# Performance work log

Hardware: AMD Instinct MI355X
Metric: run time of the kernel (lower is better)

## Reference

```python
"""One layer of a hybrid diffusion / flow-matching backbone over latent tokens, with the context as an un-noised prefix.

Inputs:  x (BATCH, SEQ, D_MODEL) noisy latent tokens (flattened GRID_W-wide grid),
         c (BATCH, D_MODEL) conditioning vector, ctx (BATCH, CTX_LEN, D_MODEL) context tokens,
         c_ctx (D_MODEL,) learned modulation vector for context tokens, plus per-layer weights.
Output:  (BATCH, SEQ, D_MODEL) final-RMSNormed latent stream.

Per layer: adaLN(c) -> RMSNorm -> one combined input projection -> parallel branches
[A: 2-D neighbourhood attention (learned 2-D relative position bias) over the latent grid plus all context keys;
 B: chunked spatial-gating MLP with a full 128x128 position-mixing matrix per channel group]
-> per-branch projection to D_MODEL -> per-channel sigmoid-gated sum -> output projection -> gated residual;
then adaLN -> RMSNorm -> PEER product-key single-neuron expert FFN -> gated residual. Final RMSNorm.
"""
import jax, jax.numpy as jnp
from jax import lax

D_MODEL = 1024
BATCH = 16
SEQ = 2048
DEPTH = 1

CTX_LEN = 256
GRID_W = 64
NA_HEADS = 8
HEAD_DIM = 64
NA_WIDTH = NA_HEADS * HEAD_DIM
NA_WIN_ROWS = 8
NA_WIN_COLS = 16
GM_GROUPS = 8
GM_CHUNK = 128
GM_WIDTH = D_MODEL // 2
GM_GROUP_DIM = GM_WIDTH // GM_GROUPS
PEER_HEADS = 8
PEER_N_KEYS = 128
PEER_EXPERTS = PEER_N_KEYS * PEER_N_KEYS
PEER_TOPK = 16
PEER_QDIM = 256
PEER_HALF = PEER_QDIM // 2
PEER_BLOCK = 128
ADA_CHUNKS = 6
EPS = 1e-6
NEG_INF = -1e30
IN_SPLITS = (NA_WIDTH, 2 * NA_WIDTH, 3 * NA_WIDTH, 3 * NA_WIDTH + GM_WIDTH,
             3 * NA_WIDTH + 2 * GM_WIDTH, 3 * NA_WIDTH + 2 * GM_WIDTH + D_MODEL)
IN_COLS = 3 * NA_WIDTH + 2 * GM_WIDTH + 2 * D_MODEL


def rmsnorm(x, g):
    xf = x.astype(jnp.float32)
    y = xf * lax.rsqrt(jnp.mean(xf * xf, axis=-1, keepdims=True) + EPS)
    return (y * g.astype(jnp.float32)).astype(x.dtype)


def layernorm(x, g):
    xf = x.astype(jnp.float32)
    xc = xf - jnp.mean(xf, axis=-1, keepdims=True)
    y = xc * lax.rsqrt(jnp.mean(xc * xc, axis=-1, keepdims=True) + EPS)
    return (y * g.astype(jnp.float32)).astype(x.dtype)


def modulate(h, shift, scale):
    return h * (1 + scale) + shift


def heads(z):
    return z.reshape(z.shape[:-1] + (NA_HEADS, HEAD_DIM))


def neighborhood_attention(q, k, v, k_ctx, v_ctx, rpb):
    """q,k,v: (B, S, H, Dh) latent; k_ctx, v_ctx: (B, C, H, Dh); rpb: (H, 2*NA_WIN_ROWS-1, 2*NA_WIN_COLS-1).
    Each latent query attends, in one softmax, to its clamped kh x NA_WIN_COLS grid window
    (with relative position bias) and to all context keys (no bias). Returns (B, S, NA_WIDTH)."""
    B, S = q.shape[0], q.shape[1]
    rows = S // GRID_W
    kh = min(NA_WIN_ROWS, rows)
    band = kh * GRID_W
    scale = HEAD_DIM ** -0.5
    qg = q.reshape(B, rows, GRID_W, NA_HEADS, HEAD_DIM)
    kg = k.reshape(B, rows, GRID_W, NA_HEADS, HEAD_DIM)
    vg = v.reshape(B, rows, GRID_W, NA_HEADS, HEAD_DIM)
    col = jnp.arange(GRID_W)
    col_start = jnp.clip(col - NA_WIN_COLS // 2, 0, GRID_W - NA_WIN_COLS)
    col_in = (col[None, :] >= col_start[:, None]) & (col[None, :] < col_start[:, None] + NA_WIN_COLS)
    band_mask = jnp.broadcast_to(col_in[:, None, :], (GRID_W, kh, GRID_W)).reshape(GRID_W, band)
    dc_idx = jnp.clip(col[None, :] - col[:, None] + NA_WIN_COLS - 1, 0, 2 * NA_WIN_COLS - 2)

    def row_step(r):
        rs = jnp.clip(r - NA_WIN_ROWS // 2, 0, rows - kh)
        q_r = lax.dynamic_index_in_dim(qg, r, axis=1, keepdims=False)
        k_b = lax.dynamic_slice_in_dim(kg, rs, kh, axis=1).reshape(B, band, NA_HEADS, HEAD_DIM)
        v_b = lax.dynamic_slice_in_dim(vg, rs, kh, axis=1).reshape(B, band, NA_HEADS, HEAD_DIM)
        dr_idx = rs + jnp.arange(kh) - r + NA_WIN_ROWS - 1
        bias = rpb[:, dr_idx][:, :, dc_idx]
        bias = bias.transpose(0, 2, 1, 3).reshape(NA_HEADS, GRID_W, band).astype(jnp.float32)
        s_loc = jnp.einsum('bqhd,bkhd->bhqk', q_r, k_b).astype(jnp.float32) * scale + bias
        s_loc = jnp.where(band_mask, s_loc, NEG_INF)
        s_ctx = jnp.einsum('bqhd,bchd->bhqc', q_r, k_ctx).astype(jnp.float32) * scale
        p = jax.nn.softmax(jnp.concatenate([s_loc, s_ctx], axis=-1), axis=-1).astype(v.dtype)
        return (jnp.einsum('bhqk,bkhd->bqhd', p[..., :band], v_b)
                + jnp.einsum('bhqc,bchd->bqhd', p[..., band:], v_ctx))

    o = lax.map(row_step, jnp.arange(rows))
    return jnp.moveaxis(o, 0, 1).reshape(B, S, NA_WIDTH)


def context_attention(q, k, v):
    """Context queries attend to all context keys (no position). (B, C, H, Dh) -> (B, C, NA_WIDTH)."""
    s = jnp.einsum('bqhd,bkhd->bhqk', q, k).astype(jnp.float32) * (HEAD_DIM ** -0.5)
    p = jax.nn.softmax(s, axis=-1).astype(v.dtype)
    o = jnp.einsum('bhqk,bkhd->bqhd', p, v)
    return o.reshape(o.shape[0], o.shape[1], NA_WIDTH)


def spatial_gating(gu, gv, ln_g, ws, bs):
    """gMLP spatial gating unit over chunks of GM_CHUNK positions: u * (W_s norm(v) + b),
    one full (bidirectional) W_s per channel group. gu, gv: (B, L, GM_WIDTH)."""
    B, L, _ = gv.shape
    n = L // GM_CHUNK
    u = jax.nn.gelu(gu)
    vn = layernorm(jax.nn.gelu(gv), ln_g)
    vg = vn.reshape(B, n, GM_CHUNK, GM_GROUPS, GM_GROUP_DIM)
    mixed = jnp.einsum('gpq,bnqgd->bnpgd', ws, vg) + bs.T[:, :, None]
    return u * mixed.reshape(B, L, GM_WIDTH)


def merge_branches(y_a, y_b, ga, gb, w_pa, w_pb, w_out):
    m = jax.nn.sigmoid(ga) * (y_a @ w_pa) + jax.nn.sigmoid(gb) * (y_b @ w_pb)
    return m @ w_out


def peer_ffn(h, wq, sub_keys, expert_u, expert_v):
    """PEER: per head, product-key retrieval of PEER_TOPK single-neuron experts out of PEER_N_KEYS^2;
    output = sum_heads sum_e g_e * gelu(u_e . x) * v_e. h: (B, L, D)."""
    B, L, D = h.shape
    blocks = h.reshape(B * L // PEER_BLOCK, PEER_BLOCK, D)

    def block(xb):
        q = (xb @ wq).reshape(PEER_BLOCK, PEER_HEADS, 2, PEER_HALF)
        s = jnp.einsum('thpd,hpkd->thpk', q, sub_keys).astype(jnp.float32)
        s_top, i_top = lax.top_k(s, PEER_TOPK)
        cand_s = (s_top[:, :, 0, :, None] + s_top[:, :, 1, None, :]).reshape(PEER_BLOCK, PEER_HEADS, PEER_TOPK * PEER_TOPK)
        cand_i = (i_top[:, :, 0, :, None] * PEER_N_KEYS + i_top[:, :, 1, None, :]).reshape(PEER_BLOCK, PEER_HEADS, PEER_TOPK * PEER_TOPK)
        best_s, best_pos = lax.top_k(cand_s, PEER_TOPK)
        experts = jnp.take_along_axis(cand_i, best_pos, axis=-1)
        g = jax.nn.softmax(best_s, axis=-1)
        act = jax.nn.gelu(jnp.einsum('thkd,td->thk', expert_u[experts], xb).astype(jnp.float32))
        wgt = (g * act).astype(xb.dtype)
        return jnp.einsum('thk,thkd->td', wgt, expert_v[experts])

    return lax.map(block, blocks).reshape(B, L, D)


def setup_inputs(seed: int = 0) -> dict:
    key = jax.random.key(seed)
    ks = jax.random.split(key, 21)
    nrm = jax.random.normal
    return {
        'x': nrm(ks[0], (BATCH, SEQ, D_MODEL), jnp.float32),
        'c': nrm(ks[1], (BATCH, D_MODEL), jnp.float32),
        'ctx': nrm(ks[2], (BATCH, CTX_LEN, D_MODEL), jnp.float32),
        'c_ctx': nrm(ks[3], (D_MODEL,), jnp.float32),
        'ada_w': nrm(ks[4], (DEPTH, D_MODEL, ADA_CHUNKS * D_MODEL), jnp.float32) * (0.3 * D_MODEL ** -0.5),
        'ada_b': nrm(ks[5], (DEPTH, ADA_CHUNKS * D_MODEL), jnp.float32) * 0.02,
        'norm1_g': 1.0 + 0.01 * nrm(ks[6], (DEPTH, D_MODEL), jnp.float32),
        'norm2_g': 1.0 + 0.01 * nrm(ks[7], (DEPTH, D_MODEL), jnp.float32),
        'w_in': nrm(ks[8], (DEPTH, D_MODEL, IN_COLS), jnp.float32) * D_MODEL ** -0.5,
        'na_rpb': nrm(ks[9], (DEPTH, NA_HEADS, 2 * NA_WIN_ROWS - 1, 2 * NA_WIN_COLS - 1), jnp.float32) * 0.1,
        'gm_ln_g': 1.0 + 0.01 * nrm(ks[10], (DEPTH, GM_WIDTH), jnp.float32),
        'gm_ws': nrm(ks[11], (DEPTH, GM_GROUPS, GM_CHUNK, GM_CHUNK), jnp.float32) * GM_CHUNK ** -0.5,
        'gm_bs': 1.0 + 0.02 * nrm(ks[12], (DEPTH, GM_GROUPS, GM_CHUNK), jnp.float32),
        'w_proj_a': nrm(ks[13], (DEPTH, NA_WIDTH, D_MODEL), jnp.float32) * NA_WIDTH ** -0.5,
        'w_proj_b': nrm(ks[14], (DEPTH, GM_WIDTH, D_MODEL), jnp.float32) * GM_WIDTH ** -0.5,
        'w_out': nrm(ks[15], (DEPTH, D_MODEL, D_MODEL), jnp.float32) * D_MODEL ** -0.5,
        'peer_wq': nrm(ks[16], (DEPTH, D_MODEL, PEER_HEADS * PEER_QDIM), jnp.float32) * D_MODEL ** -0.5,
        'peer_keys': nrm(ks[17], (DEPTH, PEER_HEADS, 2, PEER_N_KEYS, PEER_HALF), jnp.float32) * PEER_HALF ** -0.5,
        'peer_u': nrm(ks[18], (DEPTH, PEER_EXPERTS, D_MODEL), jnp.float32) * D_MODEL ** -0.5,
        'peer_v': nrm(ks[19], (DEPTH, PEER_EXPERTS, D_MODEL), jnp.float32) * 0.5,
        'final_g': 1.0 + 0.01 * nrm(ks[20], (D_MODEL,), jnp.float32),
    }


def reference(x, c, ctx, c_ctx, ada_w, ada_b, norm1_g, norm2_g, w_in, na_rpb, gm_ln_g, gm_ws, gm_bs,
              w_proj_a, w_proj_b, w_out, peer_wq, peer_keys, peer_u, peer_v, final_g):
    for layer in range(DEPTH):
        last = layer == DEPTH - 1
        sh1, sc1, g1, sh2, sc2, g2 = jnp.split(
            (jax.nn.silu(c) @ ada_w[layer] + ada_b[layer])[:, None, :], ADA_CHUNKS, axis=-1)
        csh1, csc1, cg1, csh2, csc2, cg2 = jnp.split(
            jax.nn.silu(c_ctx) @ ada_w[layer] + ada_b[layer], ADA_CHUNKS, axis=-1)
        w = w_in[layer]
        h = modulate(rmsnorm(x, norm1_g[layer]), sh1, sc1)
        hc = modulate(rmsnorm(ctx, norm1_g[layer]), csh1, csc1)
        q, k, v, gu, gv, ga, gb = jnp.split(h @ w, IN_SPLITS, axis=-1)
        if last:
            k_c, v_c = jnp.split(hc @ w[:, NA_WIDTH:3 * NA_WIDTH], 2, axis=-1)
        else:
            qc, k_c, v_c, guc, gvc, gac, gbc = jnp.split(hc @ w, IN_SPLITS, axis=-1)
        y_a = neighborhood_attention(heads(q), heads(k), heads(v), heads(k_c), heads(v_c), na_rpb[layer])
        y_b = spatial_gating(gu, gv, gm_ln_g[layer], gm_ws[layer], gm_bs[layer])
        x = x + g1 * merge_branches(y_a, y_b, ga, gb, w_proj_a[layer], w_proj_b[layer], w_out[layer])
        h2 = modulate(rmsnorm(x, norm2_g[layer]), sh2, sc2)
        x = x + g2 * peer_ffn(h2, peer_wq[layer], peer_keys[layer], peer_u[layer], peer_v[layer])
        if not last:
            yc_a = context_attention(heads(qc), heads(k_c), heads(v_c))
            yc_b = spatial_gating(guc, gvc, gm_ln_g[layer], gm_ws[layer], gm_bs[layer])
            ctx = ctx + cg1 * merge_branches(yc_a, yc_b, gac, gbc, w_proj_a[layer], w_proj_b[layer], w_out[layer])
            hc2 = modulate(rmsnorm(ctx, norm2_g[layer]), csh2, csc2)
            ctx = ctx + cg2 * peer_ffn(hc2, peer_wq[layer], peer_keys[layer], peer_u[layer], peer_v[layer])
    return rmsnorm(x, final_g)
```

## Files before the change

kernel.hip:

```cpp
#include <hip/hip_runtime.h>
#include <hip/hip_cooperative_groups.h>
#include <cstdio>
namespace cg = cooperative_groups;

#define LAS __attribute__((address_space(3)))
typedef _Float16 h16;
typedef _Float16 h16x2 __attribute__((ext_vector_type(2)));
typedef _Float16 h16x4 __attribute__((ext_vector_type(4)));
typedef _Float16 h16x8 __attribute__((ext_vector_type(8)));
typedef float f32x4 __attribute__((ext_vector_type(4)));
typedef float f32x2 __attribute__((ext_vector_type(2)));
typedef int i32x4 __attribute__((ext_vector_type(4)));
typedef int i32x2 __attribute__((ext_vector_type(2)));

constexpr int NTOK = 32768, DM = 1024, NCTXT = 4096, INC = 4608, SEQ = 2048, CTXL = 256;
constexpr int LDS_BYTES = 144 * 1024;
#ifndef REP_SEL
#define REP_SEL 1
#endif
#ifndef REP_GATH
#define REP_GATH 1
#endif
#ifndef REP_P3
#define REP_P3 1
#endif

constexpr size_t al256(size_t x) { return (x + 255) & ~(size_t)255; }
constexpr size_t OFF_WINT = 0;
constexpr size_t OFF_WPAT = OFF_WINT + (size_t)INC * DM * 2;
constexpr size_t OFF_WPBT = OFF_WPAT + (size_t)1024 * 512 * 2;
constexpr size_t OFF_WOUTT = OFF_WPBT + (size_t)1024 * 512 * 2;
constexpr size_t OFF_WQT = OFF_WOUTT + (size_t)1024 * 1024 * 2;
constexpr size_t OFF_BD = OFF_WQT + (size_t)2048 * 1024 * 2;
constexpr size_t OFF_U16 = OFF_BD + (size_t)2048 * 256 * 2;
constexpr size_t OFF_V16 = OFF_U16 + (size_t)16384 * 1024 * 2;
constexpr size_t OFF_WS16 = OFF_V16 + (size_t)16384 * 1024 * 2;
constexpr size_t OFF_MODP = OFF_WS16 + (size_t)8 * 128 * 128 * 2;
constexpr size_t OFF_MOD = OFF_MODP + (size_t)16 * 17 * 6144 * 4;
constexpr size_t OFF_R1 = al256(OFF_MOD + (size_t)17 * 6144 * 4);
constexpr size_t OFF_QB = OFF_R1 + (size_t)NTOK * DM * 2;
constexpr size_t OFF_KB = OFF_QB + (size_t)NTOK * 512 * 2;
constexpr size_t OFF_VT = OFF_KB + (size_t)NTOK * 512 * 2;
constexpr size_t OFF_GUV = OFF_VT + (size_t)NTOK * 512 * 2;
constexpr size_t OFF_GATES = OFF_GUV + (size_t)NTOK * 1024 * 2;
constexpr size_t OFF_MM = OFF_GATES + (size_t)NTOK * 2048 * 2;
constexpr size_t OFF_BAR = OFF_MM + (size_t)NTOK * DM * 2;
constexpr size_t WS_END = OFF_BAR + 256;
constexpr size_t OFF_U8 = OFF_U16;
constexpr size_t OFF_USC = OFF_U16 + (size_t)16384 * 1024;
constexpr size_t OFF_V8 = OFF_V16;
constexpr size_t OFF_VSC = OFF_V16 + (size_t)16384 * 1024;
constexpr size_t OFF_M1 = OFF_QB;
constexpr size_t OFF_SC16 = OFF_QB;
constexpr size_t OFF_Q16 = OFF_GATES;
constexpr size_t OFF_HC = OFF_MM;
constexpr size_t OFF_KC = OFF_HC + (size_t)NCTXT * DM * 2;
constexpr size_t OFF_VCT = OFF_KC + (size_t)NCTXT * 512 * 2;
static_assert(OFF_M1 + (size_t)NTOK * DM * 4 <= OFF_GATES, "m1 alias");
static_assert(WS_END <= (size_t)512 * 1024 * 1024, "workspace");

struct Params {
    const float* in[21];
    float* out;
    unsigned char* ws;
};
enum { I_X = 0, I_C, I_CTX, I_CCTX, I_ADAW, I_ADAB, I_N1G, I_N2G, I_WIN, I_RPB, I_LNG, I_GMWS, I_GMBS, I_WPA, I_WPB, I_WOUT, I_WQ, I_KEYS, I_PU, I_PV, I_FG };

__device__ __forceinline__ int launder(int x) { asm volatile("" : "+v"(x)); return x; }
__device__ __forceinline__ int fresh_tid() { int t = threadIdx.x; asm volatile("" : "+v"(t)); return t; }

__device__ __forceinline__ float sigmoidf_(float x) { return __builtin_amdgcn_rcpf(1.0f + __expf(-x)); }
__device__ __forceinline__ float gelu_tanh(float x) {
    const float t = 0.7978845608028654f * (x + 0.044715f * x * x * x);
    return x * __builtin_amdgcn_rcpf(1.0f + __expf(-2.0f * t));
}
__device__ __forceinline__ float silu_(float x) { return x * __builtin_amdgcn_rcpf(1.0f + __expf(-x)); }
__device__ __forceinline__ float wave_sum(float v) {
#pragma unroll
    for (int o = 32; o > 0; o >>= 1) v += __shfl_xor(v, o);
    return v;
}
__device__ __forceinline__ h16x8 pack8(f32x4 a, f32x4 b) {
    h16x8 o;
    o[0] = (h16)a[0]; o[1] = (h16)a[1]; o[2] = (h16)a[2]; o[3] = (h16)a[3];
    o[4] = (h16)b[0]; o[5] = (h16)b[1]; o[6] = (h16)b[2]; o[7] = (h16)b[3];
    return o;
}


__device__ __forceinline__ void grid_bar(unsigned* ctr, unsigned& epoch, unsigned nblk) {
    __syncthreads();
    epoch += 1u;
    if (threadIdx.x == 0) {
        __builtin_amdgcn_fence(__ATOMIC_RELEASE, "agent");
        asm volatile("s_waitcnt vmcnt(0)" ::: "memory");
        __hip_atomic_fetch_add(ctr, 1u, __ATOMIC_RELAXED, __HIP_MEMORY_SCOPE_AGENT);
        const unsigned target = epoch * nblk;
        unsigned spins = 0;
        while (__hip_atomic_load(ctr, __ATOMIC_RELAXED, __HIP_MEMORY_SCOPE_AGENT) < target) { __builtin_amdgcn_s_sleep(2); if (++spins > (1u << 24)) break; }
        __builtin_amdgcn_fence(__ATOMIC_ACQUIRE, "agent");
        asm volatile("s_waitcnt vmcnt(0)" ::: "memory");
    }
    __syncthreads();
}

namespace pg8 {
constexpr int BM = 256, BK = 64, HALF = 128, HTB = HALF * BK * 2, STAGE_BYTES = 8 * HTB, NXCD = 8, WGM = 8;
__device__ __forceinline__ int lds_byte(int r, int c) { const int st = (r >> 4) * 2 + (c >> 5), rr = r & 15, cc = c & 31, ob = rr * 64 + cc * 2; return st * 1024 + (ob ^ (((ob >> 9) & 1) << 5)); }
__device__ __forceinline__ void stage_rc(int b, int& R, int& C) { const int st = b / 1024, sb = b % 1024, swz = sb ^ (((sb >> 9) & 1) << 5); R = (st >> 1) * 16 + swz / 64; C = (st & 1) * 32 + (swz % 64) / 2; }
__device__ __forceinline__ int perm32(int rho) { const int n = rho >> 4, i = rho & 15; return 8 * (i >> 2) + 4 * n + (i & 3); }

struct Unit { int pm, pn; };
struct Gemm { const void* A; const void* Bt; int lda, ldb, M, N, K, a_pn_bytes; };

struct StaticOrder {
    int nM, nN, nwg, G, c;
    __device__ void init(int M, int N, int G_, int c_) { nM = M / BM; nN = N / BM; nwg = nM * nN; G = G_; c = c_; }
    __device__ bool next(int i, Unit& u) const {
        const long L = (long)i * G + c; if (L >= nwg) return false;
        int wgid = (int)L; { const int q = nwg / NXCD, r = nwg % NXCD, xcd = wgid % NXCD, off = wgid / NXCD; wgid = (xcd < r ? xcd * (q + 1) : r * (q + 1) + (xcd - r) * q) + off; }
        const int nig = WGM * nN, gid = wgid / nig, fm = gid * WGM, gsz = (nM - fm) < WGM ? (nM - fm) : WGM;
        u.pm = fm + ((wgid % nig) % gsz); u.pn = (wgid % nig) / gsz; return true;
    }
};

template <class Epi>
__device__ __forceinline__ void gemm_phase(LAS unsigned char* lds, const Gemm g, const StaticOrder& S, const Epi& E) {
    const int tid = fresh_tid(), wid = __builtin_amdgcn_readfirstlane(tid >> 6), lane = tid & 63, wr = wid >> 2, wc = wid & 3, fr = lane & 15, fq = lane >> 4;
    const int K = g.K, nt = K / BK;
    unsigned voffA[2], voffB[2];
#pragma unroll
    for (int i = 0; i < 2; ++i) { int R, C; stage_rc(tid * 16 + i * 8192, R, C); const int Rb = (R & ~31) + perm32(R & 31);
// ... 216 lines not shown
    __device__ __forceinline__ void operator()(const AccT& acc, const pg8::Unit& u, int wr, int wc, int fr, int fq) const {
        const int row0 = u.pm * 256 + wr * 64 + fr, col0 = u.pn * 256 + wc * 32 + 8 * fq;
#pragma unroll
        for (int ai = 0; ai < 2; ++ai)
#pragma unroll
            for (int m = 0; m < 4; ++m) {
                const int row = row0 + ai * 128 + m * 16;
#pragma unroll
                for (int bj = 0; bj < 2; ++bj) {
                    const int col = col0 + bj * 128;
                    const h16x8 gt = *(const h16x8*)(gates + (size_t)row * 2048 + 1024 + col);
                    const h16x8 mi = *(const h16x8*)(m1 + (size_t)row * 1024 + col);
                    f32x4 p0 = (f32x4){(float)mi[0], (float)mi[1], (float)mi[2], (float)mi[3]}, p1 = (f32x4){(float)mi[4], (float)mi[5], (float)mi[6], (float)mi[7]};
                    const f32x4 v0 = acc[ai][bj][m][0], v1 = acc[ai][bj][m][1];
#pragma unroll
                    for (int i = 0; i < 4; ++i) { p0[i] += v0[i] * (float)gt[i]; p1[i] += v1[i] * (float)gt[4 + i]; }
                    *(h16x8*)(mm + (size_t)row * 1024 + col) = pack8(p0, p1);
                }
            }
    }
};
struct EpiX1 {
    const float* x; const float* mod; float* x1;
    __device__ __forceinline__ void operator()(const AccT& acc, const pg8::Unit& u, int wr, int wc, int fr, int fq) const {
        const int row0 = u.pm * 256 + wr * 64 + fr, col0 = u.pn * 256 + wc * 32 + 8 * fq;
        const int b = (u.pm * 256) >> 11;
#pragma unroll
        for (int bj = 0; bj < 2; ++bj) {
            const int col = col0 + bj * 128;
            const float* gp = mod + (size_t)b * 6144 + 2 * 1024 + col;
            const f32x4 g0 = *(const f32x4*)gp, g1 = *(const f32x4*)(gp + 4);
#pragma unroll
            for (int ai = 0; ai < 2; ++ai)
#pragma unroll
                for (int m = 0; m < 4; ++m) {
                    const int row = row0 + ai * 128 + m * 16;
                    const float* xi = x + (size_t)row * 1024 + col;
                    const f32x4 x0 = *(const f32x4*)xi, x1v = *(const f32x4*)(xi + 4);
                    float* o = x1 + (size_t)row * 1024 + col;
                    *(f32x4*)o = x0 + g0 * acc[ai][bj][m][0]; *(f32x4*)(o + 4) = x1v + g1 * acc[ai][bj][m][1];
                }
        }
    }
};
struct EpiH16 {
    h16* o; int ldc;
    __device__ __forceinline__ void operator()(const AccT& acc, const pg8::Unit& u, int wr, int wc, int fr, int fq) const {
        const int row0 = u.pm * 256 + wr * 64 + fr, col0 = u.pn * 256 + wc * 32 + 8 * fq;
#pragma unroll
        for (int ai = 0; ai < 2; ++ai)
#pragma unroll
            for (int m = 0; m < 4; ++m) {
                const int row = row0 + ai * 128 + m * 16;
#pragma unroll
                for (int bj = 0; bj < 2; ++bj)
                    *(h16x8*)(o + (size_t)row * ldc + col0 + bj * 128) = pack8(acc[ai][bj][m][0], acc[ai][bj][m][1]);
            }
    }
};

__device__ __forceinline__ void cvt_tile(const float* __restrict__ src, h16* __restrict__ dst, int tile) {
    const size_t i = (size_t)tile * 4096 + threadIdx.x * 8;
    const f32x4 a = *(const f32x4*)(src + i), b = *(const f32x4*)(src + i + 4);
    *(h16x8*)(dst + i) = pack8(a, b);
}
__device__ __forceinline__ void tr_tile(const float* __restrict__ src, h16* __restrict__ dst, int K, int N, int tile, float* lds) {
    const int ntn = N / 64, tk = tile / ntn, tn = tile % ntn, tid = threadIdx.x;
#pragma unroll
    for (int ps = 0; ps < 2; ++ps) {
        const int k = ps * 32 + (tid >> 4), n = (tid & 15) * 4;
        const f32x4 v = *(const f32x4*)(src + (size_t)(tk * 64 + k) * N + tn * 64 + n);
        lds[k * 65 + n] = v[0]; lds[k * 65 + n + 1] = v[1]; lds[k * 65 + n + 2] = v[2]; lds[k * 65 + n + 3] = v[3];
    }
    __syncthreads();
    {
        const int n = tid >> 3, ks = (tid & 7) * 8;
        h16x8 o;
#pragma unroll
        for (int i = 0; i < 8; ++i) o[i] = (h16)lds[(ks + i) * 65 + n];
        *(h16x8*)(dst + (size_t)(tn * 64 + n) * K + tk * 64 + ks) = o;
    }
    __syncthreads();
}
__device__ __forceinline__ void cvt8_rows(const float* __restrict__ src, unsigned char* __restrict__ dst, float* __restrict__ inv, int tile) {
    const int wid = threadIdx.x >> 6, lane = threadIdx.x & 63;
    const size_t row = (size_t)tile * 8 + wid;
    const float* r = src + row * 1024 + lane * 16;
    f32x4 a[4]; float mx = 0.f;
#pragma unroll
    for (int i = 0; i < 4; ++i) { a[i] = *(const f32x4*)(r + 4 * i); mx = fmaxf(mx, fmaxf(fmaxf(fabsf(a[i][0]), fabsf(a[i][1])), fmaxf(fabsf(a[i][2]), fabsf(a[i][3])))); }
#pragma unroll
    for (int o = 32; o > 0; o >>= 1) mx = fmaxf(mx, __shfl_xor(mx, o));
    int ex2 = 0; float sc = 1.0f;
    if (mx > 0.f) { (void)frexpf(mx, &ex2); int k = 8 - ex2; k = k > 100 ? 100 : (k < -100 ? -100 : k); sc = ldexpf(1.0f, k); }
    i32x4 w;
#pragma unroll
    for (int i = 0; i < 4; ++i) {
        int pk = __builtin_amdgcn_cvt_pk_fp8_f32(a[i][0] * sc, a[i][1] * sc, 0, false);
        pk = __builtin_amdgcn_cvt_pk_fp8_f32(a[i][2] * sc, a[i][3] * sc, pk, true);
        w[i] = pk;
    }
    *(i32x4*)(dst + row * 1024 + lane * 16) = w;
    if (lane == 0) inv[2 * row] = 1.0f / sc;
}
__device__ __forceinline__ void cvt4_rows(const float* __restrict__ src, unsigned char* __restrict__ dst, float* __restrict__ inv, int tile) {
    const int wid = threadIdx.x >> 6, lane = threadIdx.x & 63;
    const size_t row = (size_t)tile * 8 + wid;
    const float* r = src + row * 1024 + lane * 16;
    f32x4 a[4]; float mx = 0.f;
#pragma unroll
    for (int i = 0; i < 4; ++i) { a[i] = *(const f32x4*)(r + 4 * i); mx = fmaxf(mx, fmaxf(fmaxf(fabsf(a[i][0]), fabsf(a[i][1])), fmaxf(fabsf(a[i][2]), fabsf(a[i][3])))); }
#pragma unroll
    for (int o = 32; o > 0; o >>= 1) mx = fmaxf(mx, __shfl_xor(mx, o));
    const float sc = (mx > 1e-30f) ? 6.0f / mx : 1.0f;
    int w0 = 0, w1 = 0;
    w0 = __builtin_amdgcn_cvt_scalef32_pk_fp4_f32(w0, a[0][0] * sc, a[0][1] * sc, 1.0f, 0);
    w0 = __builtin_amdgcn_cvt_scalef32_pk_fp4_f32(w0, a[0][2] * sc, a[0][3] * sc, 1.0f, 1);
    w0 = __builtin_amdgcn_cvt_scalef32_pk_fp4_f32(w0, a[1][0] * sc, a[1][1] * sc, 1.0f, 2);
    w0 = __builtin_amdgcn_cvt_scalef32_pk_fp4_f32(w0, a[1][2] * sc, a[1][3] * sc, 1.0f, 3);
    w1 = __builtin_amdgcn_cvt_scalef32_pk_fp4_f32(w1, a[2][0] * sc, a[2][1] * sc, 1.0f, 0);
    w1 = __builtin_amdgcn_cvt_scalef32_pk_fp4_f32(w1, a[2][2] * sc, a[2][3] * sc, 1.0f, 1);
    w1 = __builtin_amdgcn_cvt_scalef32_pk_fp4_f32(w1, a[3][0] * sc, a[3][1] * sc, 1.0f, 2);
    w1 = __builtin_amdgcn_cvt_scalef32_pk_fp4_f32(w1, a[3][2] * sc, a[3][3] * sc, 1.0f, 3);
    *(i32x2*)(dst + row * 512 + lane * 8) = (i32x2){w0, w1};
    if (lane == 0) inv[2 * row] = 1.0f / sc;
}
__device__ __forceinline__ void wqk_tile(const float* __restrict__ wq, const float* __restrict__ keys, h16* __restrict__ wt, int tile, float* lds) {
    const int ct = tile >> 4, hp = tile & 15, tid = threadIdx.x;
    float* sA = lds;
    float* sB = lds + 64 * 129;
#pragma unroll
    for (int i = 0; i < 4; ++i) {
        const int e = (i * 512 + tid) * 4, r = e >> 7, d = e & 127;
        const f32x4 v = *(const f32x4*)(wq + (size_t)(ct * 64 + r) * 2048 + hp * 128 + d);
        sA[r * 129 + d] = v[0]; sA[r * 129 + d + 1] = v[1]; sA[r * 129 + d + 2] = v[2]; sA[r * 129 + d + 3] = v[3];
    }
#pragma unroll
    for (int i = 0; i < 8; ++i) {
        const int e = (i * 512 + tid) * 4, k = e >> 7, d = e & 127;
        const f32x4 v = *(const f32x4*)(keys + (size_t)(hp * 128 + k) * 128 + d);
        sB[k * 129 + d] = v[0]; sB[k * 129 + d + 1] = v[1]; sB[k * 129 + d + 2] = v[2]; sB[k * 129 + d + 3] = v[3];
    }
    __syncthreads();
    const int c = tid >> 3, kg = (tid & 7) * 16;
    float acc[16];
#pragma unroll
    for (int j = 0; j < 16; ++j) acc[j] = 0.f;
#pragma unroll 4
    for (int d = 0; d < 128; ++d) {
        const float a = sA[c * 129 + d];
#pragma unroll
        for (int j = 0; j < 16; ++j) acc[j] += a * sB[(kg + j) * 129 + d];
    }
#pragma unroll
    for (int j = 0; j < 16; ++j) wt[(size_t)(hp * 128 + kg + j) * 1024 + ct * 64 + c] = (h16)acc[j];
    __syncthreads();
}
__device__ void phase0(const Params& p, float* lds) {
    unsigned char* ws = p.ws;
    const int tid = threadIdx.x, wid = tid >> 6, lane = tid & 63;
    for (int ib = blockIdx.x; ib < 256; ib += gridDim.x) {
        if (wid < 6) {
            const int item = ib * 6 + wid, cg64 = item % 96, kc = item / 96;
            const int col = cg64 * 64 + lane, k0 = kc * 64;
            float sv[17], acc[17];
#pragma unroll
            for (int b = 0; b < 17; ++b) {
                const float cv = (b < 16) ? p.in[I_C][b * 1024 + k0 + lane] : p.in[I_CCTX][k0 + lane];
                sv[b] = silu_(cv); acc[b] = 0.f;
            }
            const float* wp = p.in[I_ADAW] + (size_t)k0 * 6144 + col;
            for (int j = 0; j < 64; ++j) {
                const float w = wp[(size_t)j * 6144];
#pragma unroll
                for (int b = 0; b < 17; ++b) acc[b] += __builtin_bit_cast(float, __builtin_amdgcn_readlane(__builtin_bit_cast(int, sv[b]), j)) * w;
            }
            float* mp = (float*)(ws + OFF_MODP);
#pragma unroll
            for (int b = 0; b < 17; ++b) mp[((size_t)kc * 17 + b) * 6144 + col] = acc[b];
        }
    }
    constexpr int T0 = 2048, T1 = T0 + 2048, T2 = T1 + 32, T3 = T2, T4 = T3 + 1152, T5 = T4 + 128, T6 = T5 + 128, T7 = T6 + 256, T8 = T7 + 256;
    for (int t = blockIdx.x; t < T8; t += gridDim.x) {
        if (t < T0) cvt4_rows(p.in[I_PU], ws + OFF_U8, (float*)(ws + OFF_USC), t);
        else if (t < T1) cvt8_rows(p.in[I_PV], ws + OFF_V8, (float*)(ws + OFF_USC) + 1, t - T0);
        else if (t < T2) cvt_tile(p.in[I_GMWS], (h16*)(ws + OFF_WS16), t - T1);
        else if (t < T3) {
            const int e = (t - T2) * 4096 + tid * 8;
            const int row = e >> 8, cc = e & 255, h = row >> 8, pp = (row >> 7) & 1, k = row & 127, pq = cc >> 7, d = cc & 127;
            h16x8 o = {0, 0, 0, 0, 0, 0, 0, 0};
            if (pp == pq) {
                const float* kp = p.in[I_KEYS] + ((size_t)((h * 2 + pp) * 128 + k)) * 128 + d;
                o = pack8(*(const f32x4*)kp, *(const f32x4*)(kp + 4));
            }
            *(h16x8*)((h16*)(ws + OFF_BD) + e) = o;
        }
        else if (t < T4) tr_tile(p.in[I_WIN], (h16*)(ws + OFF_WINT), 1024, INC, t - T3, lds);
        else if (t < T5) tr_tile(p.in[I_WPA], (h16*)(ws + OFF_WPAT), 512, 1024, t - T4, lds);
        else if (t < T6) tr_tile(p.in[I_WPB], (h16*)(ws + OFF_WPBT), 512, 1024, t - T5, lds);
        else if (t < T7) tr_tile(p.in[I_WOUT], (h16*)(ws + OFF_WOUTT), 1024, 1024, t - T6, lds);
        else wqk_tile(p.in[I_WQ], p.in[I_KEYS], (h16*)(ws + OFF_WQT), t - T7, lds);
    }
}

__device__ __forceinline__ void norm_rows(const float* __restrict__ src, h16* __restrict__ dst, int row_begin, int rows_per_wave, const float* sA, const float* sB) {
    const int tid_ = fresh_tid();
    const int wid = tid_ >> 6, lane = tid_ & 63;
    f32x4 a[4], bsh[4];
#pragma unroll
    for (int c = 0; c < 4; ++c) { a[c] = *(const f32x4*)(sA + c * 256 + lane * 4); bsh[c] = *(const f32x4*)(sB + c * 256 + lane * 4); }
    for (int i = 0; i < rows_per_wave; i += 2) {
        const size_t row = (size_t)row_begin + wid * rows_per_wave + i;
        f32x4 v[2][4]; float ss[2];
#pragma unroll
        for (int q = 0; q < 2; ++q) {
            ss[q] = 0.f;
#pragma unroll
            for (int c = 0; c < 4; ++c) { v[q][c] = *(const f32x4*)(src + (row + q) * 1024 + c * 256 + lane * 4); ss[q] += v[q][c][0] * v[q][c][0] + v[q][c][1] * v[q][c][1] + v[q][c][2] * v[q][c][2] + v[q][c][3] * v[q][c][3]; }
        }
#pragma unroll
        for (int o = 32; o > 0; o >>= 1) { const float t0 = __shfl_xor(ss[0], o), t1 = __shfl_xor(ss[1], o); ss[0] += t0; ss[1] += t1; }
#pragma unroll
        for (int q = 0; q < 2; ++q) {
            const float r = rsqrtf(ss[q] * (1.0f / 1024.0f) + 1e-6f);
#pragma unroll
            for (int c = 0; c < 4; ++c) {
                h16x4 o;
#pragma unroll
                for (int j = 0; j < 4; ++j) o[j] = (h16)(v[q][c][j] * r * a[c][j] + bsh[c][j]);
                *(h16x4*)(dst + (row + q) * 1024 + c * 256 + lane * 4) = o;
            }
        }
    }
}
__device__ void phase1(const Params& p, float* lds) {
    unsigned char* ws = p.ws;
    const int tid = threadIdx.x;
    const float* mp = (const float*)(ws + OFF_MODP);
    const float* bias = p.in[I_ADAB];
    float* sA = lds; float* sB = lds + 1024; float* cA = lds + 2048; float* cB = lds + 3072;
    {
        float* mod = (float*)(ws + OFF_MOD);
        for (int e = blockIdx.x * 512 + tid; e < 17 * 6144; e += gridDim.x * 512) {
            float s = bias[e % 6144];
#pragma unroll
            for (int kc = 0; kc < 16; ++kc) s += mp[(size_t)kc * 17 * 6144 + e];
            mod[e] = s;
        }
    }
    for (int col = tid; col < 1024; col += 512) {
        float sh = bias[col], sc = bias[1024 + col];
#pragma unroll
        for (int kc = 0; kc < 16; ++kc) { sh += mp[((size_t)kc * 17 + 16) * 6144 + col]; sc += mp[((size_t)kc * 17 + 16) * 6144 + 1024 + col]; }
        cA[col] = p.in[I_N1G][col] * (1.0f + sc); cB[col] = sh;
    }
    for (int rg = blockIdx.x; rg < 256; rg += gridDim.x) {
        const int b = rg >> 4;
        __syncthreads();
        for (int col = tid; col < 1024; col += 512) {
            float sh = bias[col], sc = bias[1024 + col];
#pragma unroll
            for (int kc = 0; kc < 16; ++kc) { sh += mp[((size_t)kc * 17 + b) * 6144 + col]; sc += mp[((size_t)kc * 17 + b) * 6144 + 1024 + col]; }
            sA[col] = p.in[I_N1G][col] * (1.0f + sc); sB[col] = sh;
        }
        __syncthreads();
        norm_rows(p.in[I_X], (h16*)(ws + OFF_R1), rg * 128, 16, sA, sB);
        norm_rows(p.in[I_CTX], (h16*)(ws + OFF_HC), rg * 16, 2, cA, cB);
    }
// ... 322 lines not shown
                        const int h = h0 + q;
                        const float bj = s_top[(2 * h + 1) * 16 + li];
#pragma unroll
                        for (int m = 0; m < 4; ++m) { cv[q][m] = s_top[(2 * h) * 16 + grp + 4 * m] + bj; kk[q][m] = key32(__builtin_bit_cast(unsigned, cv[q][m])); }
                        T[q] = 0;
                    }
                    for (int bit = 31; bit >= 0; --bit) {
#pragma unroll
                        for (int q = 0; q < 4; ++q) {
                            const unsigned cand = T[q] | (1u << bit);
                            int cn = 0;
#pragma unroll
                            for (int m = 0; m < 4; ++m) cn += __popcll(__ballot(kk[q][m] >= cand));
                            T[q] = (cn >= 16) ? cand : T[q];
                        }
                    }
#pragma unroll
                    for (int q = 0; q < 4; ++q) {
                        const int h = h0 + q;
                        int cnt_gt = 0;
#pragma unroll
                        for (int m = 0; m < 4; ++m) cnt_gt += __popcll(__ballot(kk[q][m] > T[q]));
                        const int need = 16 - cnt_gt;
                        int eq_before = 0, sel_before = 0;
#pragma unroll
                        for (int m = 0; m < 4; ++m) {
                            const unsigned long long em = __ballot(kk[q][m] == T[q]);
                            const int myeq = eq_before + __popcll(em & lm);
                            const bool sel = (kk[q][m] > T[q]) || (kk[q][m] == T[q] && myeq < need);
                            const unsigned long long sm = __ballot(sel);
                            const int pos = sel_before + __popcll(sm & lm);
                            if (sel) {
                                ex[h * 16 + pos] = i_top[(2 * h) * 16 + grp + 4 * m] * 128 + i_top[(2 * h + 1) * 16 + li];
                                sc[h * 16 + pos] = cv[q][m];
                            }
                            eq_before += __popcll(em); sel_before += __popcll(sm);
                        }
                    }
                }
                LDS_FENCE();
#pragma unroll
                for (int half = 0; half < 2; ++half) {
                    const int e = half * 64 + lane;
                    const float v = sc[e];
                    const float mx = row16_allmax(v);
                    const float pe = __expf(v - mx);
                    const float sm = row16_allsum(pe);
                    const float gate = pe * __builtin_amdgcn_rcpf(sm);
                    const int eid = ex[e];
                    const int pos = __hip_atomic_fetch_add(cnt + (eid >> 8), 1, __ATOMIC_RELAXED, __HIP_MEMORY_SCOPE_WORKGROUP);
                    uns_m[e] = eid | (pos << 14); uns_g[e] = gate;
                }
                LDS_FENCE();
                {
                    const int c = cnt[lane];
                    const int incl = wave_incl_scan(c);
                    base[lane] = incl - c;
                    LDS_FENCE();
#pragma unroll
                    for (int i = 0; i < 2; ++i) {
                        const int rm = uns_m[i * 64 + lane]; const float rg = uns_g[i * 64 + lane];
                        const int eid = rm & 16383, pos = rm >> 14;
                        const int dst = tt * 128 + base[eid >> 8] + pos;
                        se[dst] = (unsigned short)eid; sw[dst] = rg;
                    }
                    LDS_FENCE();
                }
            }
          }
          const int round = it5 - lead;
          if (round >= 0 && round < 4) {
            const size_t tok0 = (size_t)tg * 128 + wid * 16 + round * 4;
            LAS unsigned short* se = (LAS unsigned short*)(wl + 4608 + (round & 1) * 3072);
            LAS float* sw = (LAS float*)(wl + 4608 + (round & 1) * 3072 + 1024);
            const size_t tokg = tok0 + grp;
            const LAS unsigned short* me = se + grp * 128; LAS float* mw = sw + grp * 128;
            {
                const int li = launder(tid) & 15;
                h16x8 xr[2][4];
#pragma unroll
                for (int c = 0; c < 2; ++c)
#pragma unroll
                    for (int j = 0; j < 4; ++j) xr[c][j] = *(const h16x8*)(H2 + tokg * 1024 + c * 512 + li * 32 + 8 * j);
                i32x4 ru[4][2]; float su[4], sv[4];
#define ULD(J, S_) do { const int e_ = me[(S_)]; const unsigned char* up_ = U4 + (size_t)e_ * 512 + li * 16; ru[J][0] = *(const i32x4*)up_; ru[J][1] = *(const i32x4*)(up_ + 256); { const f32x2 s2_ = *(const f32x2*)(USC + 2 * e_); su[J] = s2_.x; sv[J] = s2_.y; } } while (0)
#define UCP(J, S_) do { float d = 0.f; \
        _Pragma("unroll") for (int c = 0; c < 2; ++c) _Pragma("unroll") for (int k = 0; k < 4; ++k) { const h16x8 xv = xr[c][k]; const int w_ = ru[J][c][k]; \
            d = __builtin_amdgcn_fdot2(__builtin_amdgcn_cvt_scalef32_pk_f16_fp4(w_, 1.0f, 0), (h16x2){xv[0], xv[1]}, d, false); \
            d = __builtin_amdgcn_fdot2(__builtin_amdgcn_cvt_scalef32_pk_f16_fp4(w_, 1.0f, 1), (h16x2){xv[2], xv[3]}, d, false); \
            d = __builtin_amdgcn_fdot2(__builtin_amdgcn_cvt_scalef32_pk_f16_fp4(w_, 1.0f, 2), (h16x2){xv[4], xv[5]}, d, false); \
            d = __builtin_amdgcn_fdot2(__builtin_amdgcn_cvt_scalef32_pk_f16_fp4(w_, 1.0f, 3), (h16x2){xv[6], xv[7]}, d, false); } \
        d = row16_sum_to_lane15(d); \
        const float wt_ = mw[(S_)] * gelu_tanh(d * su[J]) * sv[J]; if (li == 15) mw[(S_)] = wt_; } while (0)
                ULD(0, 0); ULD(1, 1); ULD(2, 2); ULD(3, 3);
#pragma unroll 1
                for (int s = 0; s < 128; s += 4) {
                    UCP(0, s);     if (s + 4 < 128) ULD(0, s + 4);
                    UCP(1, s + 1); if (s + 5 < 128) ULD(1, s + 5);
                    UCP(2, s + 2); if (s + 6 < 128) ULD(2, s + 6);
                    UCP(3, s + 3); if (s + 7 < 128) ULD(3, s + 7);
                }
#undef ULD
#undef UCP
            }
            LDS_FENCE();
            {
                const int li = launder(tid) & 15;
                float acc[64];
#pragma unroll
                for (int i = 0; i < 64; ++i) acc[i] = 0.f;
                i32x4 rv[4][4];
#define VLD(J, S_) do { const int e_ = me[(S_)]; const unsigned char* vp_ = V8 + (size_t)e_ * 1024 + li * 16; \
        _Pragma("unroll") for (int c = 0; c < 4; ++c) rv[J][c] = *(const i32x4*)(vp_ + c * 256); } while (0)
#define VCP(J, S_) do { const float wt_ = mw[(S_)]; \
        _Pragma("unroll") for (int c = 0; c < 4; ++c) _Pragma("unroll") for (int k = 0; k < 4; ++k) { \
            const f32x2 lo = __builtin_amdgcn_cvt_pk_f32_fp8(rv[J][c][k], false), hi = __builtin_amdgcn_cvt_pk_f32_fp8(rv[J][c][k], true); \
            acc[c * 16 + 4 * k] += wt_ * lo.x; acc[c * 16 + 4 * k + 1] += wt_ * lo.y; acc[c * 16 + 4 * k + 2] += wt_ * hi.x; acc[c * 16 + 4 * k + 3] += wt_ * hi.y; } } while (0)
                VLD(0, 0); VLD(1, 1); VLD(2, 2); VLD(3, 3);
#pragma unroll 1
                for (int s = 0; s < 128; s += 4) {
                    VCP(0, s);     if (s + 4 < 128) VLD(0, s + 4);
                    VCP(1, s + 1); if (s + 5 < 128) VLD(1, s + 5);
                    VCP(2, s + 2); if (s + 6 < 128) VLD(2, s + 6);
                    VCP(3, s + 3); if (s + 7 < 128) VLD(3, s + 7);
                }
#undef VLD
#undef VCP
                float* xo = p.out + tokg * 1024 + li * 16;
                const int b = (int)(tokg >> 11);
                const float* g2 = mod + (size_t)b * 6144 + 5 * 1024 + li * 16;
                const float* fg = p.in[I_FG] + li * 16;
                float ss = 0.f;
#pragma unroll
                for (int c = 0; c < 4; ++c) {
#pragma unroll
                    for (int q4 = 0; q4 < 4; ++q4) {
                        const f32x4 xv = *(const f32x4*)(xo + c * 256 + q4 * 4), gv = *(const f32x4*)(g2 + c * 256 + q4 * 4);
#pragma unroll
                        for (int j = 0; j < 4; ++j) { const float t = xv[j] + gv[j] * acc[c * 16 + q4 * 4 + j]; acc[c * 16 + q4 * 4 + j] = t; ss += t * t; }
                    }
                    asm volatile("" : "+v"(ss) :: "memory");
                }
#pragma unroll
                for (int o = 8; o > 0; o >>= 1) ss += __shfl_xor(ss, o);
                const float r = rsqrtf(ss * (1.0f / 1024.0f) + 1e-6f);
#pragma unroll
                for (int c = 0; c < 4; ++c) {
#pragma unroll
                    for (int q4 = 0; q4 < 4; ++q4) {
                        const f32x4 fv = *(const f32x4*)(fg + c * 256 + q4 * 4);
                        f32x4 ov;
#pragma unroll
                        for (int j = 0; j < 4; ++j) ov[j] = acc[c * 16 + q4 * 4 + j] * r * fv[j];
                        *(f32x4*)(xo + c * 256 + q4 * 4) = ov;
                    }
                    asm volatile("" ::: "memory");
                }
            }
            LDS_FENCE();
          }
        }
    }
}

__global__ void __launch_bounds__(512, 2) mega(Params p) {
    extern __shared__ __attribute__((aligned(16))) unsigned char shm[];
    LAS unsigned char* lds = (LAS unsigned char*)shm;
    cg::grid_group grid = cg::this_grid();
    unsigned char* ws = p.ws;
    const int G = (int)gridDim.x, c = (int)blockIdx.x;
    unsigned* bar = (unsigned*)(ws + OFF_BAR); unsigned epoch = 0;

    if (p.ws == nullptr) grid.sync();
    phase0(p, (float*)shm);
    grid_bar(bar, epoch, (unsigned)G);
    phase1(p, (float*)shm);
    grid_bar(bar, epoch, (unsigned)G);
    {
        pg8::StaticOrder S; S.init(NTOK, INC, G, c);
        pg8::Gemm g{ws + OFF_R1, ws + OFF_WINT, 1024, 1024, NTOK, INC, 1024, 0};
        EpiIn E{(h16*)(ws + OFF_QB), (h16*)(ws + OFF_KB), (h16*)(ws + OFF_VT), (h16*)(ws + OFF_GUV), (h16*)(ws + OFF_GATES)};
        pg8::gemm_phase(lds, g, S, E);
        pg8::StaticOrder S2; S2.init(NCTXT, 1024, G, c);
        pg8::Gemm g2{ws + OFF_HC, ws + OFF_WINT + (size_t)512 * 1024 * 2, 1024, 1024, NCTXT, 1024, 1024, 0};
        EpiCtx E2{(h16*)(ws + OFF_KC), (h16*)(ws + OFF_VCT)};
        pg8::gemm_phase(lds, g2, S2, E2);
    }
    grid_bar(bar, epoch, (unsigned)G);
    {
        for (int rep3 = 0; rep3 < REP_P3; ++rep3) {
        for (int u = c; u < 512; u += G) attn_unit(p, u);
        for (int n = c; n < 256; n += G) sgu_unit(p, n, lds);
        }
    }
    grid_bar(bar, epoch, (unsigned)G);
    {
        pg8::StaticOrder S; S.init(NTOK, 1024, G, c);
        pg8::Gemm ga{ws + OFF_R1, ws + OFF_WPAT, 1024, 512, NTOK, 1024, 512, 0};
        EpiM1 E1{(h16*)(ws + OFF_M1), (const h16*)(ws + OFF_GATES)};
        pg8::gemm_phase(lds, ga, S, E1);
        pg8::Gemm gb{ws + OFF_R1 + 1024, ws + OFF_WPBT, 1024, 512, NTOK, 1024, 512, 0};
        EpiM2 E2{(const h16*)(ws + OFF_M1), (const h16*)(ws + OFF_GATES), (h16*)(ws + OFF_MM)};
        pg8::gemm_phase(lds, gb, S, E2);
    }
    grid_bar(bar, epoch, (unsigned)G);
    {
        pg8::StaticOrder S; S.init(NTOK, 1024, G, c);
        pg8::Gemm g{ws + OFF_MM, ws + OFF_WOUTT, 1024, 1024, NTOK, 1024, 1024, 0};
        EpiX1 E{p.in[I_X], (const float*)(ws + OFF_MOD), p.out};
        pg8::gemm_phase(lds, g, S, E);
    }
    grid_bar(bar, epoch, (unsigned)G);
    phase6(p, (float*)shm);
    grid_bar(bar, epoch, (unsigned)G);
    {
        pg8::StaticOrder S; S.init(NTOK, 2048, G, c);
        pg8::Gemm g{ws + OFF_R1, ws + OFF_WQT, 1024, 1024, NTOK, 2048, 1024, 0};
        EpiH16 E{(h16*)(ws + OFF_SC16), 2048};
        pg8::gemm_phase(lds, g, S, E);
    }
    grid_bar(bar, epoch, (unsigned)G);
    peer_phase(p, lds, bar, epoch);
}

extern "C" void kernel_launch(void* const* d_in, const int* in_sizes, int n_in, void* d_out, int out_size, void* d_ws, size_t ws_size, hipStream_t stream) {
    static int grid_blocks = 0;
    if (!grid_blocks) {
// ... 18 lines not shown
```

Baseline: 2.400 ms.

## Interleave PEER U/V expert rows and fuse up/down passes into one loop

```diff
diff --git a/kernel.hip b/kernel.hip
--- a/kernel.hip
+++ b/kernel.hip
@@ -47,7 +47,7 @@
 constexpr size_t OFF_BAR = OFF_MM + (size_t)NTOK * DM * 2;
 constexpr size_t WS_END = OFF_BAR + 256;
 constexpr size_t OFF_U8 = OFF_U16;
-constexpr size_t OFF_USC = OFF_U16 + (size_t)16384 * 1024;
+constexpr size_t OFF_USC = OFF_V16;
 constexpr size_t OFF_V8 = OFF_V16;
 constexpr size_t OFF_VSC = OFF_V16 + (size_t)16384 * 1024;
 constexpr size_t OFF_M1 = OFF_QB;
@@ -430,7 +430,7 @@
     }
     __syncthreads();
 }
-__device__ __forceinline__ void cvt8_rows(const float* __restrict__ src, unsigned char* __restrict__ dst, float* __restrict__ inv, int tile) {
+__device__ __forceinline__ void cvt8_rows(const float* __restrict__ src, unsigned char* __restrict__ dst, float* __restrict__ inv, int tile, int dstride = 1024) {
     const int wid = threadIdx.x >> 6, lane = threadIdx.x & 63;
     const size_t row = (size_t)tile * 8 + wid;
     const float* r = src + row * 1024 + lane * 16;
@@ -448,10 +448,10 @@
         pk = __builtin_amdgcn_cvt_pk_fp8_f32(a[i][2] * sc, a[i][3] * sc, pk, true);
         w[i] = pk;
     }
-    *(i32x4*)(dst + row * 1024 + lane * 16) = w;
+    *(i32x4*)(dst + row * dstride + lane * 16) = w;
     if (lane == 0) inv[2 * row] = 1.0f / sc;
 }
-__device__ __forceinline__ void cvt4_rows(const float* __restrict__ src, unsigned char* __restrict__ dst, float* __restrict__ inv, int tile) {
+__device__ __forceinline__ void cvt4_rows(const float* __restrict__ src, unsigned char* __restrict__ dst, float* __restrict__ inv, int tile, int dstride = 512) {
     const int wid = threadIdx.x >> 6, lane = threadIdx.x & 63;
     const size_t row = (size_t)tile * 8 + wid;
     const float* r = src + row * 1024 + lane * 16;
@@ -470,7 +470,7 @@
     w1 = __builtin_amdgcn_cvt_scalef32_pk_fp4_f32(w1, a[2][2] * sc, a[2][3] * sc, 1.0f, 1);
     w1 = __builtin_amdgcn_cvt_scalef32_pk_fp4_f32(w1, a[3][0] * sc, a[3][1] * sc, 1.0f, 2);
     w1 = __builtin_amdgcn_cvt_scalef32_pk_fp4_f32(w1, a[3][2] * sc, a[3][3] * sc, 1.0f, 3);
-    *(i32x2*)(dst + row * 512 + lane * 8) = (i32x2){w0, w1};
+    *(i32x2*)(dst + row * dstride + lane * 8) = (i32x2){w0, w1};
     if (lane == 0) inv[2 * row] = 1.0f / sc;
 }
 __device__ __forceinline__ void wqk_tile(const float* __restrict__ wq, const float* __restrict__ keys, h16* __restrict__ wt, int tile, float* lds) {
@@ -530,8 +530,8 @@
     }
     constexpr int T0 = 2048, T1 = T0 + 2048, T2 = T1 + 32, T3 = T2, T4 = T3 + 1152, T5 = T4 + 128, T6 = T5 + 128, T7 = T6 + 256, T8 = T7 + 256;
     for (int t = blockIdx.x; t < T8; t += gridDim.x) {
-        if (t < T0) cvt4_rows(p.in[I_PU], ws + OFF_U8, (float*)(ws + OFF_USC), t);
-        else if (t < T1) cvt8_rows(p.in[I_PV], ws + OFF_V8, (float*)(ws + OFF_USC) + 1, t - T0);
+        if (t < T0) cvt4_rows(p.in[I_PU], ws + OFF_U8, (float*)(ws + OFF_USC), t, 1536);
+        else if (t < T1) cvt8_rows(p.in[I_PV], ws + OFF_U8 + 512, (float*)(ws + OFF_USC) + 1, t - T0, 1536);
         else if (t < T2) cvt_tile(p.in[I_GMWS], (h16*)(ws + OFF_WS16), t - T1);
         else if (t < T3) {
             const int e = (t - T2) * 4096 + tid * 8;
@@ -1020,50 +1020,33 @@
                 for (int c = 0; c < 2; ++c)
 #pragma unroll
                     for (int j = 0; j < 4; ++j) xr[c][j] = *(const h16x8*)(H2 + tokg * 1024 + c * 512 + li * 32 + 8 * j);
-                i32x4 ru[4][2]; float su[4], sv[4];
-#define ULD(J, S_) do { const int e_ = me[(S_)]; const unsigned char* up_ = U4 + (size_t)e_ * 512 + li * 16; ru[J][0] = *(const i32x4*)up_; ru[J][1] = *(const i32x4*)(up_ + 256); { const f32x2 s2_ = *(const f32x2*)(USC + 2 * e_); su[J] = s2_.x; sv[J] = s2_.y; } } while (0)
-#define UCP(J, S_) do { float d = 0.f; \
+                float acc[64];
+#pragma unroll
+                for (int i = 0; i < 64; ++i) acc[i] = 0.f;
+                i32x4 ru[2][2], rv[2][4]; float su[2], sv[2];
+#define ELD(J, S_) do { const int e_ = me[(S_)]; const unsigned char* rp_ = U4 + (size_t)e_ * 1536 + li * 16; \
+        ru[J][0] = *(const i32x4*)rp_; ru[J][1] = *(const i32x4*)(rp_ + 256); \
+        _Pragma("unroll") for (int c = 0; c < 4; ++c) rv[J][c] = *(const i32x4*)(rp_ + 512 + c * 256); \
+        { const f32x2 s2_ = *(const f32x2*)(USC + 2 * e_); su[J] = s2_.x; sv[J] = s2_.y; } } while (0)
+#define ECP(J, S_) do { float d = 0.f; \
         _Pragma("unroll") for (int c = 0; c < 2; ++c) _Pragma("unroll") for (int k = 0; k < 4; ++k) { const h16x8 xv = xr[c][k]; const int w_ = ru[J][c][k]; \
             d = __builtin_amdgcn_fdot2(__builtin_amdgcn_cvt_scalef32_pk_f16_fp4(w_, 1.0f, 0), (h16x2){xv[0], xv[1]}, d, false); \
             d = __builtin_amdgcn_fdot2(__builtin_amdgcn_cvt_scalef32_pk_f16_fp4(w_, 1.0f, 1), (h16x2){xv[2], xv[3]}, d, false); \
             d = __builtin_amdgcn_fdot2(__builtin_amdgcn_cvt_scalef32_pk_f16_fp4(w_, 1.0f, 2), (h16x2){xv[4], xv[5]}, d, false); \
             d = __builtin_amdgcn_fdot2(__builtin_amdgcn_cvt_scalef32_pk_f16_fp4(w_, 1.0f, 3), (h16x2){xv[6], xv[7]}, d, false); } \
-        d = row16_sum_to_lane15(d); \
-        const float wt_ = mw[(S_)] * gelu_tanh(d * su[J]) * sv[J]; if (li == 15) mw[(S_)] = wt_; } while (0)
-                ULD(0, 0); ULD(1, 1); ULD(2, 2); ULD(3, 3);
-#pragma unroll 1
-                for (int s = 0; s < 128; s += 4) {
-                    UCP(0, s);     if (s + 4 < 128) ULD(0, s + 4);
-                    UCP(1, s + 1); if (s + 5 < 128) ULD(1, s + 5);
-                    UCP(2, s + 2); if (s + 6 < 128) ULD(2, s + 6);
-                    UCP(3, s + 3); if (s + 7 < 128) ULD(3, s + 7);
-                }
-#undef ULD
-#undef UCP
-            }
-            LDS_FENCE();
-            {
-                const int li = launder(tid) & 15;
-                float acc[64];
-#pragma unroll
-                for (int i = 0; i < 64; ++i) acc[i] = 0.f;
-                i32x4 rv[4][4];
-#define VLD(J, S_) do { const int e_ = me[(S_)]; const unsigned char* vp_ = V8 + (size_t)e_ * 1024 + li * 16; \
-        _Pragma("unroll") for (int c = 0; c < 4; ++c) rv[J][c] = *(const i32x4*)(vp_ + c * 256); } while (0)
-#define VCP(J, S_) do { const float wt_ = mw[(S_)]; \
+        d = row16_allsum(d); \
+        const float wt_ = mw[(S_)] * gelu_tanh(d * su[J]) * sv[J]; \
         _Pragma("unroll") for (int c = 0; c < 4; ++c) _Pragma("unroll") for (int k = 0; k < 4; ++k) { \
             const f32x2 lo = __builtin_amdgcn_cvt_pk_f32_fp8(rv[J][c][k], false), hi = __builtin_amdgcn_cvt_pk_f32_fp8(rv[J][c][k], true); \
             acc[c * 16 + 4 * k] += wt_ * lo.x; acc[c * 16 + 4 * k + 1] += wt_ * lo.y; acc[c * 16 + 4 * k + 2] += wt_ * hi.x; acc[c * 16 + 4 * k + 3] += wt_ * hi.y; } } while (0)
-                VLD(0, 0); VLD(1, 1); VLD(2, 2); VLD(3, 3);
+                ELD(0, 0); ELD(1, 1);
 #pragma unroll 1
-                for (int s = 0; s < 128; s += 4) {
-                    VCP(0, s);     if (s + 4 < 128) VLD(0, s + 4);
-                    VCP(1, s + 1); if (s + 5 < 128) VLD(1, s + 5);
-                    VCP(2, s + 2); if (s + 6 < 128) VLD(2, s + 6);
-                    VCP(3, s + 3); if (s + 7 < 128) VLD(3, s + 7);
+                for (int s = 0; s < 128; s += 2) {
+                    ECP(0, s);     if (s + 2 < 128) ELD(0, s + 2);
+                    ECP(1, s + 1); if (s + 3 < 128) ELD(1, s + 3);
                 }
-#undef VLD
-#undef VCP
+#undef ELD
+#undef ECP
                 float* xo = p.out + tokg * 1024 + li * 16;
                 const int b = (int)(tokg >> 11);
                 const float* g2 = mod + (size_t)b * 6144 + 5 * 1024 + li * 16;
@@ -1079,8 +1062,7 @@
                     }
                     asm volatile("" : "+v"(ss) :: "memory");
                 }
-#pragma unroll
-                for (int o = 8; o > 0; o >>= 1) ss += __shfl_xor(ss, o);
+                ss = row16_allsum(ss);
                 const float r = rsqrtf(ss * (1.0f / 1024.0f) + 1e-6f);
 #pragma unroll
                 for (int c = 0; c < 4; ++c) {
```

New measurement: 2.324 ms. -3.2%, faster.
